# Performance work log

Hardware: AMD Instinct MI355X
Metric: run time of the kernel (lower is better)

## Reference

```python
import math
import jax, jax.numpy as jnp
from jax import lax
import numpy as np

D_MODEL = 1024
BATCH = 16
SEQ = 256
DEPTH = 2
DEC_BATCH = 2
DEC_SEQ = 1024
PAST_LEN = 512

GRID_W = 64
HEAD_DIM = 64
MIX_A = D_MODEL // 2
MIX_B = D_MODEL // 4
MIX_C = D_MODEL - MIX_A - MIX_B
N_HEADS_A = MIX_A // (2 * HEAD_DIM)
KEY_DIM_B = HEAD_DIM
VAL_DIM_B = HEAD_DIM
N_HEADS_B = MIX_B // VAL_DIM_B
N_HEADS_C = MIX_C // HEAD_DIM
N_KV_C = N_HEADS_C // 2
GQA_GROUP = N_HEADS_C // N_KV_C
D_FF = 4 * D_MODEL
Q_BLOCK = 128
CHUNK = 64
ROPE_THETA = 10000.0
ROPE_AXIS_PAIRS = HEAD_DIM // 4
ALPHA = (2 * DEPTH) ** 0.25
BETA = (8 * DEPTH) ** -0.25
LN_EPS = 1e-6
RMS_EPS = 1e-6
F_MIN = 1e-6
PROJ_SIZES = (MIX_A, MIX_A, MIX_A,
              N_HEADS_B * KEY_DIM_B, N_HEADS_B * KEY_DIM_B,
              N_HEADS_B * KEY_DIM_B,
              N_HEADS_B * VAL_DIM_B, N_HEADS_B * VAL_DIM_B,
              MIX_C, N_KV_C * HEAD_DIM, N_KV_C * HEAD_DIM)
N_IN = sum(PROJ_SIZES)


def _layernorm(x, g, b):
    xf = x.astype(jnp.float32)
    mu = jnp.mean(xf, axis=-1, keepdims=True)
    var = jnp.mean(jnp.square(xf - mu), axis=-1, keepdims=True)
    return ((xf - mu) * lax.rsqrt(var + LN_EPS)).astype(x.dtype) * g + b


def _rmsnorm(x, g):
    xf = x.astype(jnp.float32)
    y = xf * lax.rsqrt(jnp.mean(jnp.square(xf), axis=-1, keepdims=True) + RMS_EPS)
    return y.astype(x.dtype) * g


def _axial_rope_tables(n_tokens):
    rows = n_tokens // GRID_W
    row = jnp.repeat(jnp.arange(rows, dtype=jnp.float32), GRID_W)
    col = (jnp.arange(rows * GRID_W) % GRID_W).astype(jnp.float32)
    inv = ROPE_THETA ** (-jnp.arange(ROPE_AXIS_PAIRS, dtype=jnp.float32) / ROPE_AXIS_PAIRS)
    ang = jnp.concatenate([row[:, None] * inv, col[:, None] * inv], axis=-1)
    return jnp.cos(ang), jnp.sin(ang)


def _apply_rope(x, cos, sin):
    shp = x.shape
    bshape = (1, cos.shape[0]) + (1,) * (x.ndim - 3) + (cos.shape[1],)
    c, s = cos.reshape(bshape), sin.reshape(bshape)
    xf = x.astype(jnp.float32).reshape(shp[:-1] + (HEAD_DIM // 2, 2))
    x1, x2 = xf[..., 0], xf[..., 1]
    out = jnp.stack([x1 * c - x2 * s, x1 * s + x2 * c], axis=-1)
    return out.reshape(shp).astype(x.dtype)


def _query_block_sweep(fn, q):
    B, T = q.shape[:2]
    nb = T // Q_BLOCK
    qb = jnp.moveaxis(q.reshape((B, nb, Q_BLOCK) + q.shape[2:]), 1, 0)
    out = jnp.moveaxis(lax.map(fn, qb), 0, 1)
    return out.reshape((B, T) + out.shape[3:])


def _diff_attn_block(qb, k, v, lam):
    s = jnp.einsum('bqhmd,bkhmd->bhmqk', qb, k).astype(jnp.float32) * HEAD_DIM ** -0.5
    p = jax.nn.softmax(s, axis=-1)
    w = p[:, :, 0] - lam * p[:, :, 1]
    return jnp.einsum('bhqk,bkhe->bqhe', w.astype(v.dtype), v)


def _gqa_block(qb, k, v):
    s = jnp.einsum('bqngd,bknd->bngqk', qb, k).astype(jnp.float32) * HEAD_DIM ** -0.5
    p = jax.nn.softmax(s, axis=-1).astype(v.dtype)
    return jnp.einsum('bngqk,bknd->bqngd', p, v)


def _log_forget(x, lb):
    lb = lb.astype(jnp.float32)
    f = lb + (1.0 - lb) * jax.nn.sigmoid(x.astype(jnp.float32))
    return jnp.log(jnp.maximum(f, F_MIN))


def _hgrn2_scan(q, k, v, g, s0):
    B, T, H, DK = q.shape
    DV = v.shape[-1]
    nc = T // CHUNK

    def chunks(a):
        a = a.astype(jnp.float32).reshape((B, nc, CHUNK) + a.shape[2:])
        return jnp.moveaxis(a, 1, 0)

    causal = jnp.tril(jnp.ones((CHUNK, CHUNK), dtype=bool))[None, :, :, None, None]

    def step(S, xs):
        qc, kc, vc, gc = xs
        b = jnp.cumsum(gc, axis=1)
        o_inter = jnp.einsum('bthk,bhkv->bthv', qc * jnp.exp(b), S)
        diff = b[:, :, None] - b[:, None, :]
        decay = jnp.where(causal, jnp.exp(jnp.where(causal, diff, 0.0)), 0.0)
        attn = jnp.einsum('bthk,bshk,btshk->bths', qc, kc, decay)
        o_intra = jnp.einsum('bths,bshv->bthv', attn, vc)
        b_end = b[:, -1]
        S = jnp.exp(b_end)[..., None] * S + jnp.einsum(
            'bshk,bshv->bhkv', kc * jnp.exp(b_end[:, None] - b), vc)
        return S, o_inter + o_intra

    s_fin, o = lax.scan(step, s0.astype(jnp.float32), (chunks(q), chunks(k), chunks(v), chunks(g)))
    return jnp.moveaxis(o, 0, 1).reshape(B, T, H, DV), s_fin


def _token_mixer(h, lp, li, rope, ctx):
    B, T, _ = h.shape
    z = h @ lp['w_in']
    qa, ka, va, qb, fb_f, fb_b, ib, gb, qc, kc, vc = jnp.split(
        z, np.cumsum(PROJ_SIZES)[:-1].tolist(), axis=-1)
    qa = qa.reshape(B, T, N_HEADS_A, 2, HEAD_DIM)
    ka = ka.reshape(B, T, N_HEADS_A, 2, HEAD_DIM)
    va = va.reshape(B, T, N_HEADS_A, 2 * HEAD_DIM)
    qc = _rmsnorm(qc.reshape(B, T, N_HEADS_C, HEAD_DIM), lp['qnorm_g'])
    kc = _rmsnorm(kc.reshape(B, T, N_KV_C, HEAD_DIM), lp['knorm_g'])
    vc = vc.reshape(B, T, N_KV_C, HEAD_DIM)
    if ctx is None:
        ka_all, va_all, kc_all, vc_all = ka, va, kc, vc
        s0_f = s0_b = jnp.zeros((B, N_HEADS_B, KEY_DIM_B, VAL_DIM_B), jnp.float32)
    else:
        cos, sin = rope
        qa = _apply_rope(qa, cos, sin)
        qc = _apply_rope(qc, cos, sin)
        ka_all = jnp.concatenate([_apply_rope(ka, cos, sin), ctx[0]], axis=1)
        va_all = jnp.concatenate([va, ctx[1]], axis=1)
        kc_all = jnp.concatenate([_apply_rope(kc, cos, sin), ctx[2]], axis=1)
        vc_all = jnp.concatenate([vc, ctx[3]], axis=1)
        s0_f, s0_b = ctx[4], ctx[5]

    lam_init = 0.8 - 0.6 * math.exp(-0.3 * li)
    lam = (jnp.exp(jnp.sum(lp['lam_q1'].astype(jnp.float32) * lp['lam_k1'].astype(jnp.float32)))
           - jnp.exp(jnp.sum(lp['lam_q2'].astype(jnp.float32) * lp['lam_k2'].astype(jnp.float32)))
           + lam_init)
    oa = _query_block_sweep(lambda q: _diff_attn_block(q, ka_all, va_all, lam), qa)
    oa = _rmsnorm(oa, lp['subln_g']) * (1.0 - lam_init)

    g_f = _log_forget(fb_f, lp['lb_fwd']).reshape(B, T, N_HEADS_B, KEY_DIM_B)
    g_b = _log_forget(fb_b, lp['lb_bwd']).reshape(B, T, N_HEADS_B, KEY_DIM_B)
    qb = jax.nn.silu(qb).reshape(B, T, N_HEADS_B, KEY_DIM_B)
    vb = ib.reshape(B, T, N_HEADS_B, VAL_DIM_B)
    flip = lambda a: jnp.flip(a, axis=1)
    o_f, s_f = _hgrn2_scan(qb, -jnp.expm1(g_f), vb, g_f, s0_f)
    o_b, s_b = _hgrn2_scan(flip(qb), -jnp.expm1(flip(g_b)), flip(vb), flip(g_b), s0_b)
    ob = (o_f + flip(o_b)).astype(h.dtype)
    ob = _rmsnorm(ob, lp['gnorm_g']) * jax.nn.silu(gb.reshape(B, T, N_HEADS_B, VAL_DIM_B))

    oc = _query_block_sweep(lambda q: _gqa_block(q, kc_all, vc_all),
                            qc.reshape(B, T, N_KV_C, GQA_GROUP, HEAD_DIM))

    mixed = jnp.concatenate([oa.reshape(B, T, MIX_A), ob.reshape(B, T, MIX_B),
                             oc.reshape(B, T, MIX_C)], axis=-1)
    own = (ka, va, kc, vc, s_f.astype(h.dtype), s_b.astype(h.dtype))
    return mixed @ lp['w_out'], own


def _layer(x, mod, lp, li, rope, ctx):
    sh1, sc1, g1, sh2, sc2, g2 = jnp.split(mod, 6, axis=-1)
    m, own = _token_mixer(x * (1.0 + sc1) + sh1, lp, li, rope, ctx)
    x = _layernorm(ALPHA * x + g1 * m, lp['ln1_g'], lp['ln1_b'])
    hid = jnp.square(jax.nn.relu((x * (1.0 + sc2) + sh2) @ lp['w_ff1']))
    x = _layernorm(ALPHA * x + g2 * (hid @ lp['w_ff2']), lp['ln2_g'], lp['ln2_b'])
    return x, own


def setup_inputs(seed: int = 0) -> dict:
    key = jax.random.key(seed)
    ks = jax.random.split(key, 32)
    f32 = jnp.float32
    nrm = lambda k, shape, s=1.0: s * jax.random.normal(k, shape, f32)
    return {
        'x_prompt': nrm(ks[0], (BATCH, SEQ, D_MODEL)),
        'x_sample': nrm(ks[1], (DEC_BATCH, DEC_SEQ, D_MODEL)),
        'cache_a_k': nrm(ks[2], (DEC_BATCH, DEPTH, PAST_LEN, N_HEADS_A, 2, HEAD_DIM)),
        'cache_a_v': nrm(ks[3], (DEC_BATCH, DEPTH, PAST_LEN, N_HEADS_A, 2 * HEAD_DIM)),
        'cache_c_k': nrm(ks[4], (DEC_BATCH, DEPTH, PAST_LEN, N_KV_C, HEAD_DIM)),
        'cache_c_v': nrm(ks[5], (DEC_BATCH, DEPTH, PAST_LEN, N_KV_C, HEAD_DIM)),
        'state_b_fwd': nrm(ks[6], (DEC_BATCH, DEPTH, N_HEADS_B, KEY_DIM_B, VAL_DIM_B)),
        'state_b_bwd': nrm(ks[7], (DEC_BATCH, DEPTH, N_HEADS_B, KEY_DIM_B, VAL_DIM_B)),
        'c': nrm(ks[8], (DEC_BATCH, D_MODEL)),
        'c_ctx': nrm(ks[9], (D_MODEL,)),
        'w_ada': nrm(ks[10], (DEPTH, D_MODEL, 6 * D_MODEL), 0.5 * D_MODEL ** -0.5),
        'b_ada': nrm(ks[11], (DEPTH, 6 * D_MODEL), 0.02),
        'w_in': nrm(ks[12], (DEPTH, D_MODEL, N_IN), D_MODEL ** -0.5),
        'w_out': nrm(ks[13], (DEPTH, MIX_A + MIX_B + MIX_C, D_MODEL), BETA * (MIX_A + MIX_B + MIX_C) ** -0.5),
        'lam_q1': nrm(ks[14], (DEPTH, HEAD_DIM), 0.1),
        'lam_k1': nrm(ks[15], (DEPTH, HEAD_DIM), 0.1),
        'lam_q2': nrm(ks[16], (DEPTH, HEAD_DIM), 0.1),
        'lam_k2': nrm(ks[17], (DEPTH, HEAD_DIM), 0.1),
        'subln_g': 1.0 + nrm(ks[18], (DEPTH, 2 * HEAD_DIM), 0.02),
        'lb_logits_fwd': nrm(ks[19], (DEPTH, N_HEADS_B * KEY_DIM_B), 0.5),
        'lb_logits_bwd': nrm(ks[20], (DEPTH, N_HEADS_B * KEY_DIM_B), 0.5),
        'gnorm_g': 1.0 + nrm(ks[21], (DEPTH, VAL_DIM_B), 0.02),
        'qnorm_g': 1.0 + nrm(ks[22], (DEPTH, HEAD_DIM), 0.02),
        'knorm_g': 1.0 + nrm(ks[23], (DEPTH, HEAD_DIM), 0.02),
        'ln1_g': 1.0 + nrm(ks[24], (DEPTH, D_MODEL), 0.02),
        'ln1_b': nrm(ks[25], (DEPTH, D_MODEL), 0.02),
        'ln2_g': 1.0 + nrm(ks[26], (DEPTH, D_MODEL), 0.02),
        'ln2_b': nrm(ks[27], (DEPTH, D_MODEL), 0.02),
        'w_ff1': nrm(ks[28], (DEPTH, D_MODEL, D_FF), D_MODEL ** -0.5),
        'w_ff2': nrm(ks[29], (DEPTH, D_FF, D_MODEL), BETA * D_FF ** -0.5),
    }


def reference(x_prompt, x_sample, cache_a_k, cache_a_v, cache_c_k, cache_c_v, state_b_fwd,
              state_b_bwd, c, c_ctx, w_ada, b_ada, w_in, w_out, lam_q1, lam_k1, lam_q2, lam_k2,
              subln_g, lb_logits_fwd, lb_logits_bwd, gnorm_g, qnorm_g, knorm_g, ln1_g, ln1_b,
              ln2_g, ln2_b, w_ff1, w_ff2):
    sm_f = jax.nn.softmax(lb_logits_fwd.astype(jnp.float32), axis=0)
    sm_b = jax.nn.softmax(lb_logits_bwd.astype(jnp.float32), axis=0)
# ... rest of the reference not shown
```

## Files before the change

kernel.hip:

```cpp
#include <hip/hip_runtime.h>
#include <hip/hip_cooperative_groups.h>
#include <stdint.h>
#include <stdio.h>
namespace cg = cooperative_groups;

#ifndef MULTI_LAUNCH
#define MULTI_LAUNCH 0
#endif

#define DI __device__ __forceinline__
typedef unsigned short u16;
using bf16x8 = __attribute__((ext_vector_type(8))) short;
using f32x4 = __attribute__((ext_vector_type(4))) float;
typedef __bf16 bf2_t __attribute__((ext_vector_type(2)));
typedef float f2_t __attribute__((ext_vector_type(2)));
typedef unsigned u32x4 __attribute__((ext_vector_type(4)));
typedef unsigned u32x2 __attribute__((ext_vector_type(2)));

constexpr int D = 1024, NTOK = 6144, NCTX = 4096, NIN = 3328, DFF = 4096;
constexpr float ALPHA = 1.41421356237309515f;
constexpr float LOG2E = 1.44269504088896341f;
constexpr int LDS_BYTES = 75776;
constexpr int NPHASE = 18;

// ... 159 lines not shown
    d.dst = (u16*)(p.ws + O_VTALAT) + ((size_t)(li * 2 + b) * 512 + ct * 64) * 1536 + 1024 + pt * 64; d.dstride = 1536;
  } else {
    t -= T_AV;
    int bl = t / 16, r = t % 16, pt = r / 2, ct = r % 2;
    int b = bl >> 1, li = bl & 1;
    d.src = p.in[5] + ((size_t)bl * 512 + pt * 64) * 128 + ct * 64; d.sstride = 128;
    d.dst = (u16*)(p.ws + O_VTCLAT) + ((size_t)(li * 2 + b) * 128 + ct * 64) * 1536 + 1024 + pt * 64; d.dstride = 1536;
  }
  return d;
}

DI void phase0(const P& p, char* smem) {
  constexpr int N_MOD = 192, N_ROPE = 8, N_AK = 256, N_CK = 64;
  constexpr int B_ROPE = N_MOD, B_AK = B_ROPE + N_ROPE, B_CK = B_AK + N_AK, B_T = B_CK + N_CK;
  constexpr int NTILES = 1664 + 512 + 2048 + 2048 + 256 + 64;
  for (int it = blockIdx.x; it < B_T; it += gridDim.x) {
    if (it < B_ROPE) p0_mod(p, it, smem);
    else if (it < B_AK) p0_rope(p, it - B_ROPE);
    else if (it < B_CK) p0_copyk(p, it - B_AK, true);
    else p0_copyk(p, it - B_CK, false);
  }
  float* tl = (float*)smem;
  const int tid = ltid();
  const int lr = tid >> 4, lc4 = tid & 15;
  const int c = tid >> 2, rs = tid & 3;
  int t = blockIdx.x;
  f32x4 v[4];
  TDesc cur;
  if (t < NTILES) {
    cur = tdesc(p, t);
#pragma unroll
    for (int i = 0; i < 4; ++i) v[i] = *(const f32x4*)(cur.src + (size_t)(lr + 16 * i) * cur.sstride + lc4 * 4);
  }
  while (t < NTILES) {
    __syncthreads();
#pragma unroll
    for (int i = 0; i < 4; ++i) {
      float* q = tl + (lr + 16 * i) * 65 + lc4 * 4;
      q[0] = v[i].x; q[1] = v[i].y; q[2] = v[i].z; q[3] = v[i].w;
    }
    const int tn = t + gridDim.x;
    TDesc nxt = cur;
    if (tn < NTILES) {
      nxt = tdesc(p, tn);
#pragma unroll
      for (int i = 0; i < 4; ++i) v[i] = *(const f32x4*)(nxt.src + (size_t)(lr + 16 * i) * nxt.sstride + lc4 * 4);
    }
    __syncthreads();
    u32x4 o0, o1;
    {
      const float* q = tl + (rs * 16) * 65 + c;
      o0.x = pack2(q[0 * 65], q[1 * 65]);   o0.y = pack2(q[2 * 65], q[3 * 65]);
      o0.z = pack2(q[4 * 65], q[5 * 65]);   o0.w = pack2(q[6 * 65], q[7 * 65]);
      o1.x = pack2(q[8 * 65], q[9 * 65]);   o1.y = pack2(q[10 * 65], q[11 * 65]);
      o1.z = pack2(q[12 * 65], q[13 * 65]); o1.w = pack2(q[14 * 65], q[15 * 65]);
    }
    u32x4* dp = (u32x4*)(cur.dst + (size_t)c * cur.dstride + rs * 16);
    dp[0] = o0;
    dp[1] = o1;
    cur = nxt;
    t = tn;
  }
}

struct GA {
  const float* alo;
  const float* ahi;
  const float* stats;
  const float* lng;
  const float* lnb;
  const float* mods;
  int sc_off, sh_off;
  const u16* a16;
  const u16* bt;
  int K, N;
  float* xout;
  float* sout;
  u16* hid;
};

DI void epi_inproj(const P& p, int li, f32x4 (&acc)[4][4], int R0, int C0);


template <int EPI>
DI void gemm_tile(const P& p, const GA& g, int li, int m0, int n0, char* smem, u32x4 (&ra0)[4], u32x4 (&rb0)[4],
                  u32x4 (&ra1)[4], u32x4 (&rb1)[4], bool primed, int nm0, int nn0) {
  const int tid = ltid(), lane = tid & 63, wid = tid >> 6, wr = wid >> 1, wc = wid & 1;
  const int l16 = lane & 15, q4 = lane >> 4;
  u16* sA0 = (u16*)smem;
  u16* sB0 = sA0 + 128 * 72;
  u16* sA1 = sB0 + 128 * 72;
  u16* sB1 = sA1 + 128 * 72;
  float2* sStat = (float2*)(smem + 73728);
  const int K = g.K;
  const int rtype = (m0 < NCTX) ? 0 : 1 + ((m0 - NCTX) >> 10);
  const float* modv = g.mods + rtype * 6144;
  const float* fsrc = (m0 < NCTX) ? g.alo + (size_t)m0 * 1024 : g.ahi + (size_t)(m0 - NCTX) * 1024;

  if (!primed) {
    const unsigned goff_ = (unsigned)(tid >> 3) * (unsigned)g.K + (unsigned)(tid & 7) * 8u;
    const u16* ab_ = g.a16 + (size_t)m0 * g.K;
    const u16* bb_ = g.bt + (size_t)n0 * g.K;
#pragma unroll
    for (int i = 0; i < 4; ++i) {
      ra0[i] = *(const u32x4*)(ab_ + (size_t)(32 * i) * g.K + goff_);
      rb0[i] = *(const u32x4*)(bb_ + (size_t)(32 * i) * g.K + goff_);
    }
    __builtin_amdgcn_sched_barrier(0);
#pragma unroll
    for (int i = 0; i < 4; ++i) {
      ra1[i] = *(const u32x4*)(ab_ + (size_t)(32 * i) * g.K + 64 + goff_);
      rb1[i] = *(const u32x4*)(bb_ + (size_t)(32 * i) * g.K + 64 + goff_);
    }
    __builtin_amdgcn_sched_barrier(0);
  }
  __syncthreads();
  if constexpr (EPI == 1 || EPI == 3) {
    if (g.stats != nullptr && tid < 128) {
      const float4* sp = (const float4*)(g.stats + (size_t)(m0 + tid) * 32);
      float s1 = 0.f, s2 = 0.f;
#pragma unroll
      for (int i = 0; i < 8; ++i) {
        float4 v = sp[i];
        s1 += v.x + v.z;
        s2 += v.y + v.w;
      }
      float mu = s1 * (1.f / 1024.f);
      float var = s2 * (1.f / 1024.f) - mu * mu;
      sStat[tid] = make_float2(mu, rsqrtf(fmaxf(var, 0.f) + 1e-6f));
    }
  }

  f32x4 acc[4][4];
#pragma unroll
  for (int i = 0; i < 4; ++i)
#pragma unroll
    for (int j = 0; j < 4; ++j) acc[i][j] = f32x4{0.f, 0.f, 0.f, 0.f};

  const unsigned goff = (unsigned)(tid >> 3) * (unsigned)K + (unsigned)(tid & 7) * 8u;
  const unsigned loff = (unsigned)(tid >> 3) * 72u + (unsigned)(tid & 7) * 8u;
  const u16* abase = g.a16 + (size_t)m0 * K;
  const u16* bbase = g.bt + (size_t)n0 * K;
#define GLOAD(RA, RB, KT)                                                        \
  _Pragma("unroll") for (int i = 0; i < 4; ++i) {                                \
    RA[i] = *(const u32x4*)(abase + (size_t)(32 * i) * K + (KT) * 64 + goff);    \
    RB[i] = *(const u32x4*)(bbase + (size_t)(32 * i) * K + (KT) * 64 + goff);    \
  }
#define LSTORE(SA, SB, RA, RB)                                                   \
  _Pragma("unroll") for (int i = 0; i < 4; ++i) {                                \
    *(u32x4*)(SA + 32 * i * 72 + loff) = RA[i];                                  \
    *(u32x4*)(SB + 32 * i * 72 + loff) = RB[i];                                  \
  }
#define COMPUTE(SA, SB)                                                          \
  _Pragma("unroll") for (int s = 0; s < 2; ++s) {                                \
    bf16x8 af[4], bfr[4];                                                        \
    _Pragma("unroll") for (int i = 0; i < 4; ++i) {                              \
      af[i] = *(const bf16x8*)(SA + (wr * 64 + i * 16 + l16) * 72 + s * 32 + q4 * 8);  \
      bfr[i] = *(const bf16x8*)(SB + (wc * 64 + i * 16 + l16) * 72 + s * 32 + q4 * 8); \
    }                                                                            \
    _Pragma("unroll") for (int i = 0; i < 4; ++i)                                \
      _Pragma("unroll") for (int j = 0; j < 4; ++j) acc[i][j] = MFMA16(af[i], bfr[j], acc[i][j]); \
    __builtin_amdgcn_sched_barrier(0);                                           \
  }

  const int nk = K >> 6;
#define SB0 __builtin_amdgcn_sched_barrier(0)
  LSTORE(sA0, sB0, ra0, rb0);
  SB0;
  GLOAD(ra0, rb0, 2);
  SB0;
  __syncthreads();
#pragma unroll 1
  for (int kt = 0; kt < nk - 4; kt += 2) {
    SB0;
    LSTORE(sA1, sB1, ra1, rb1);
    SB0;
    GLOAD(ra1, rb1, kt + 3);
    SB0;
    COMPUTE(sA0, sB0);
    __syncthreads();
    SB0;
    LSTORE(sA0, sB0, ra0, rb0);
    SB0;
    GLOAD(ra0, rb0, kt + 4);
    SB0;
    COMPUTE(sA1, sB1);
    __syncthreads();
  }
  SB0;
  LSTORE(sA1, sB1, ra1, rb1);
  SB0;
  GLOAD(ra1, rb1, nk - 1);
  SB0;
  COMPUTE(sA0, sB0);
  __syncthreads();
  const u16* nabase = g.a16 + (size_t)nm0 * K;
  const u16* nbbase = g.bt + (size_t)nn0 * K;
  SB0;
  LSTORE(sA0, sB0, ra0, rb0);
  SB0;
  _Pragma("unroll") for (int i = 0; i < 4; ++i) {
    ra0[i] = *(const u32x4*)(nabase + (size_t)(32 * i) * K + goff);
    rb0[i] = *(const u32x4*)(nbbase + (size_t)(32 * i) * K + goff);
  }
  SB0;
  COMPUTE(sA1, sB1);
  __syncthreads();
  SB0;
  LSTORE(sA1, sB1, ra1, rb1);
  SB0;
  _Pragma("unroll") for (int i = 0; i < 4; ++i) {
    ra1[i] = *(const u32x4*)(nabase + (size_t)(32 * i) * K + 64 + goff);
    rb1[i] = *(const u32x4*)(nbbase + (size_t)(32 * i) * K + 64 + goff);
  }
  SB0;
  COMPUTE(sA0, sB0);
  __syncthreads();
  SB0;
  COMPUTE(sA1, sB1);
#undef GLOAD
#undef LSTORE
#undef COMPUTE
#undef SB0
  asm volatile("" ::: "memory");

  const int R0 = m0 + wr * 64, C0 = n0 + wc * 64;
  if constexpr (EPI == 0) {
    epi_inproj(p, li, acc, R0, C0);
  } else if constexpr (EPI == 1) {
    float gate[4], lg[4], lb[4];
#pragma unroll
    for (int j = 0; j < 4; ++j) {
      int col = C0 + j * 16 + l16;
      gate[j] = modv[g.sc_off + col];
      lg[j] = g.stats ? g.lng[col] : 1.f;
      lb[j] = g.stats ? g.lnb[col] : 0.f;
    }
    float xr[4][4][4];
#pragma unroll
    for (int i = 0; i < 4; ++i)
#pragma unroll
      for (int r = 0; r < 4; ++r)
#pragma unroll
        for (int j = 0; j < 4; ++j)
          xr[i][r][j] = fsrc[(size_t)(wr * 64 + i * 16 + q4 * 4 + r) * 1024 + C0 + j * 16 + l16];
#pragma unroll
    for (int i = 0; i < 4; ++i) {
#pragma unroll
      for (int r = 0; r < 4; ++r) {
        int lrow = wr * 64 + i * 16 + q4 * 4 + r;
        float mu = 0.f, rs = 1.f;
        if (g.stats != nullptr) {
          float2 st = sStat[lrow];
          mu = st.x;
          rs = st.y;
        }
        float s1 = 0.f, s2 = 0.f;
#pragma unroll
        for (int j = 0; j < 4; ++j) {
          int col = C0 + j * 16 + l16;
          float x = xr[i][r][j];
          x = (x - mu) * rs * lg[j] + lb[j];
          float v = ALPHA * x + gate[j] * acc[i][j][r];
          g.xout[(size_t)(m0 + lrow) * 1024 + col] = v;
          s1 += v;
          s2 += v * v;
        }
        s1 = red16(s1);
        s2 = red16(s2);
        if (l16 == 0) *(float2*)(g.sout + (size_t)(m0 + lrow) * 32 + (C0 >> 6) * 2) = make_float2(s1, s2);
      }
    }
  } else {
    float* sC = (float*)smem;
    __syncthreads();
#pragma unroll
    for (int i = 0; i < 4; ++i)
#pragma unroll
      for (int j = 0; j < 4; ++j)
#pragma unroll
        for (int r = 0; r < 4; ++r) sC[(wr * 64 + i * 16 + q4 * 4 + r) * 132 + wc * 64 + j * 16 + l16] = acc[i][j][r];
    __syncthreads();
    if constexpr (EPI == 3) {
      const int hl = lane & 31, rsel = lane >> 5;
      const int col = n0 + hl * 4;
      const f32x4 gate4 = *(const f32x4*)(modv + g.sc_off + col);
      f32x4 lg4 = {1.f, 1.f, 1.f, 1.f}, lb4 = {0.f, 0.f, 0.f, 0.f};
      if (g.stats != nullptr) {
        lg4 = *(const f32x4*)(g.lng + col);
        lb4 = *(const f32x4*)(g.lnb + col);
      }
#pragma unroll 4
      for (int pp = 0; pp < 16; ++pp) {
        const int lrow = pp * 8 + wid * 2 + rsel;
        f32x4 a = *(const f32x4*)(sC + lrow * 132 + hl * 4);
        f32x4 x = *(const f32x4*)(fsrc + (size_t)lrow * 1024 + col);
        float mu = 0.f, rs = 1.f;
        if (g.stats != nullptr) {
          float2 st = sStat[lrow];
          mu = st.x;
          rs = st.y;
        }
        x = (x - mu) * rs * lg4 + lb4;
        f32x4 v = ALPHA * x + gate4 * a;
        *(f32x4*)(g.xout + (size_t)(m0 + lrow) * 1024 + col) = v;
        float s1 = (v.x + v.y) + (v.z + v.w);
        float s2 = (v.x * v.x + v.y * v.y) + (v.z * v.z + v.w * v.w);
        s1 = red16(s1);
        s2 = red16(s2);
        if ((lane & 15) == 0) *(float2*)(g.sout + (size_t)(m0 + lrow) * 32 + ((n0 >> 6) + (hl >> 4)) * 2) = make_float2(s1, s2);
      }
    } else {
#pragma unroll
      for (int pp = 0; pp < 8; ++pp) {
        const int idx = tid + 256 * pp;
        const int lrow = idx >> 4, c8 = idx & 15;
        f32x4 a0 = *(const f32x4*)(sC + lrow * 132 + c8 * 8);
        f32x4 a1 = *(const f32x4*)(sC + lrow * 132 + c8 * 8 + 4);
        a0.x = fmaxf(a0.x, 0.f); a0.y = fmaxf(a0.y, 0.f); a0.z = fmaxf(a0.z, 0.f); a0.w = fmaxf(a0.w, 0.f);
        a1.x = fmaxf(a1.x, 0.f); a1.y = fmaxf(a1.y, 0.f); a1.z = fmaxf(a1.z, 0.f); a1.w = fmaxf(a1.w, 0.f);
        u32x4 o;
        o.x = pack2(a0.x * a0.x, a0.y * a0.y);
        o.y = pack2(a0.z * a0.z, a0.w * a0.w);
        o.z = pack2(a1.x * a1.x, a1.y * a1.y);
        o.w = pack2(a1.z * a1.z, a1.w * a1.w);
        *(u32x4*)(g.hid + (size_t)(m0 + lrow) * DFF + n0 + c8 * 8) = o;
      }
    }
  }
}

DI void epi_inproj(const P& p, int li, f32x4 (&acc)[4][4], int R0, int C0) {
  const int lane = ltid() & 63, l16 = lane & 15, q4 = lane >> 4;
  const int seg = C0 >> 6;
  const bool lat = R0 >= NCTX;
  const float2* rope = (const float2*)(p.ws + O_ROPE);
  int b, tb;
  if (!lat) { b = R0 >> 8; tb = R0 & 255; } else { b = (R0 - NCTX) >> 10; tb = (R0 - NCTX) & 1023; }

  enum { T_QA, T_KA, T_VA, T_QB, T_FF, T_FB, T_IB, T_GB, T_QC, T_KC, T_VC };
  int type, cbase;
  if (seg < 8) { type = T_QA; cbase = seg * 64; }
  else if (seg < 16) { type = T_KA; cbase = (seg - 8) * 64; }
  else if (seg < 24) { type = T_VA; cbase = (seg - 16) * 64; }
  else if (seg < 28) { type = T_QB; cbase = (seg - 24) * 64; }
  else if (seg < 32) { type = T_FF; cbase = (seg - 28) * 64; }
  else if (seg < 36) { type = T_FB; cbase = (seg - 32) * 64; }
  else if (seg < 40) { type = T_IB; cbase = (seg - 36) * 64; }
  else if (seg < 44) { type = T_GB; cbase = (seg - 40) * 64; }
  else if (seg < 48) { type = T_QC; cbase = (seg - 44) * 64; }
  else if (seg < 50) { type = T_KC; cbase = (seg - 48) * 64; }
  else { type = T_VC; cbase = (seg - 50) * 64; }

  if (type == T_QC || type == T_KC) {
    const float* gv = (type == T_QC ? p.in[22] : p.in[23]) + li * 64;
    float gj[4];
#pragma unroll
    for (int j = 0; j < 4; ++j) gj[j] = gv[j * 16 + l16];
#pragma unroll
    for (int i = 0; i < 4; ++i)
#pragma unroll
      for (int r = 0; r < 4; ++r) {
        float ss = 0.f;
#pragma unroll
// ... 40 lines not shown
  if (type == T_QA || type == T_KA || type == T_QC || type == T_KC) {
    u16* dst;
    int W;
    size_t rowbase;
    if (type == T_QA) { dst = (u16*)(p.ws + O_QA); W = 512; rowbase = (size_t)R0 * 512; }
    else if (type == T_QC) { dst = (u16*)(p.ws + O_QC); W = 256; rowbase = (size_t)R0 * 256; }
    else if (type == T_KA) {
      W = 512;
      if (!lat) { dst = (u16*)(p.ws + O_KACTX); rowbase = (size_t)R0 * 512; }
      else { dst = (u16*)(p.ws + O_KALAT); rowbase = ((size_t)(li * 2 + b) * 1536 + tb) * 512; }
    } else {
      W = 128;
      if (!lat) { dst = (u16*)(p.ws + O_KCCTX); rowbase = (size_t)R0 * 128; }
      else { dst = (u16*)(p.ws + O_KCLAT); rowbase = ((size_t)(li * 2 + b) * 1536 + tb) * 128; }
    }
#pragma unroll
    for (int i = 0; i < 4; ++i)
#pragma unroll
      for (int r = 0; r < 4; ++r) {
        size_t base = rowbase + (size_t)(i * 16 + q4 * 4 + r) * W + cbase;
#pragma unroll
        for (int j = 0; j < 4; ++j) dst[base + j * 16 + l16] = f2bf(acc[i][j][r]);
      }
  } else if (type == T_VA || type == T_VC) {
    u16* dst;
    int L;
    size_t hb;
    if (type == T_VA) {
      int h = cbase >> 7, dv0 = cbase & 127;
      if (!lat) { dst = (u16*)(p.ws + O_VTACTX); L = 256; hb = ((size_t)(b * 4 + h) * 128 + dv0) * 256; }
      else { dst = (u16*)(p.ws + O_VTALAT); L = 1536; hb = ((size_t)((li * 2 + b) * 4 + h) * 128 + dv0) * 1536; }
    } else {
      int n = cbase >> 6;
      if (!lat) { dst = (u16*)(p.ws + O_VTCCTX); L = 256; hb = ((size_t)(b * 2 + n) * 64) * 256; }
      else { dst = (u16*)(p.ws + O_VTCLAT); L = 1536; hb = ((size_t)((li * 2 + b) * 2 + n) * 64) * 1536; }
    }
#pragma unroll
    for (int i = 0; i < 4; ++i)
#pragma unroll
      for (int j = 0; j < 4; ++j) {
        uint2 o;
        o.x = pack2(acc[i][j][0], acc[i][j][1]);
        o.y = pack2(acc[i][j][2], acc[i][j][3]);
        *(uint2*)(dst + hb + (size_t)(j * 16 + l16) * L + tb + i * 16 + q4 * 4) = o;
      }
  } else {
    float* dst;
    if (type == T_QB) dst = (float*)(p.ws + O_HQ);
    else if (type == T_FF) dst = (float*)(p.ws + O_HGF);
    else if (type == T_FB) dst = (float*)(p.ws + O_HGB);
    else if (type == T_IB) dst = (float*)(p.ws + O_HI);
    else dst = (float*)(p.ws + O_HSG);
    float lbv[4] = {0.f, 0.f, 0.f, 0.f};
    if ((type == T_FF || type == T_FB) && li == 1) {
      const float* lg = (type == T_FF) ? p.in[19] : p.in[20];
#pragma unroll
      for (int j = 0; j < 4; ++j) {
        int c = cbase + j * 16 + l16;
        lbv[j] = 1.f / (1.f + expf(lg[c] - lg[256 + c]));
      }
    }
#pragma unroll
    for (int i = 0; i < 4; ++i)
#pragma unroll
      for (int r = 0; r < 4; ++r) {
        size_t base = (size_t)(R0 + i * 16 + q4 * 4 + r) * 256 + cbase;
#pragma unroll
        for (int j = 0; j < 4; ++j) {
          float v = acc[i][j][r];
          float o;
          if (type == T_QB || type == T_GB) o = v * __frcp_rn(1.f + __expf(-v));
          else if (type == T_IB) o = v;
          else {
            float sg = __frcp_rn(1.f + __expf(-v));
            float f = lbv[j] + (1.f - lbv[j]) * sg;
            o = __logf(fmaxf(f, 1e-6f));
          }
          dst[base + j * 16 + l16] = o;
        }
      }
  }
}

template <int EPI>
DI void gemm_phase(const P& p, const GA& g, int li, char* smem) {
  const int NT = g.N >> 7;
  const int xcd = blockIdx.x & 7, lb = blockIdx.x >> 3, nlb = gridDim.x >> 3;
  if (lb >= nlb) return;
  u32x4 ra0[4], rb0[4], ra1[4], rb1[4];
  bool primed = false;
  for (int t = lb; t < 6 * NT; t += nlb) {
    int mt = xcd * 6 + t % 6, nt = t / 6;
    const int tn = (t + nlb < 6 * NT) ? t + nlb : t;
    const int nmt = xcd * 6 + tn % 6, nnt = tn / 6;
    gemm_tile<EPI>(p, g, li, mt * 128, nt * 128, smem, ra0, rb0, ra1, rb1, primed, nmt * 128, nnt * 128);
    primed = true;
  }
}


template <int KW, int DV>
DI void attn_gload(const u16* Kb, int kstride, const u16* VT, int L, int kb, int tid, u32x4 (&kr)[KW / 32], u32x4 (&vr)[DV / 32]) {
  constexpr int KPR = 256 / (KW / 8);
  const unsigned koff = (unsigned)(tid / (KW / 8)) * (unsigned)kstride + (unsigned)(tid % (KW / 8)) * 8u;
  const unsigned voff = (unsigned)(tid >> 3) * (unsigned)L + (unsigned)(tid & 7) * 8u;
#pragma unroll
  for (int i = 0; i < KW / 32; ++i) {
    const u16* kbp = Kb + (size_t)(kb * 64 + KPR * i) * kstride;
    kr[i] = *(const u32x4*)(kbp + koff);
  }
#pragma unroll
  for (int i = 0; i < DV / 32; ++i) {
    const u16* vbp = VT + (size_t)(32 * i) * L + kb * 64;
    vr[i] = *(const u32x4*)(vbp + voff);
  }
}
template <int KW, int DV>
DI void attn_lstore(u16* sK, u16* sV, int tid, const u32x4 (&kr)[KW / 32], const u32x4 (&vr)[DV / 32]) {
  constexpr int KS = KW + 8;
#pragma unroll
  for (int i = 0; i < KW / 32; ++i) {
    int idx = tid + 256 * i;
    int key = idx / (KW / 8), cc = idx % (KW / 8);
    *(u32x4*)(sK + key * KS + cc * 8) = kr[i];
  }
#pragma unroll
  for (int i = 0; i < DV / 32; ++i) {
    int idx = tid + 256 * i;
    int row = idx >> 3, cc = idx & 7;
    *(u32x4*)(sV + row * 72 + cc * 8) = vr[i];
  }
}

template <int KW, int DV, int NQ>
DI void attn_compute(const u16* sK, const u16* sV, int kfo, int l16, int q4, const bf16x8 (&qf)[NQ][2],
                     f32x4 (&o)[NQ][DV / 16], float (&m)[NQ], float (&l)[NQ]) {
  constexpr int KS = KW + 8, NDT = DV / 16;
  const float c = 0.125f * LOG2E;
  f32x4 st[NQ][4];
#pragma unroll
  for (int kt = 0; kt < 4; ++kt) {
    const u16* kp = sK + (kt * 16 + l16) * KS + kfo + q4 * 8;
    bf16x8 k0 = *(const bf16x8*)kp;
    bf16x8 k1 = *(const bf16x8*)(kp + 32);
#pragma unroll
    for (int q = 0; q < NQ; ++q) {
      f32x4 z = {0.f, 0.f, 0.f, 0.f};
      z = MFMA16(k0, qf[q][0], z);
      st[q][kt] = MFMA16(k1, qf[q][1], z);
    }
  }
#pragma unroll
  for (int q = 0; q < NQ; ++q) {
    float bm = st[q][0][0];
#pragma unroll
    for (int kt = 0; kt < 4; ++kt)
#pragma unroll
      for (int r = 0; r < 4; ++r) bm = fmaxf(bm, st[q][kt][r]);
    bm = fmaxf(bm, shx(bm, 16));
    bm = fmaxf(bm, shx(bm, 32));
    const float mn = fmaxf(m[q], bm);
    const float alpha = ex2((m[q] - mn) * c);
    m[q] = mn;
    float ps = 0.f;
#pragma unroll
    for (int kt = 0; kt < 4; ++kt)
#pragma unroll
      for (int r = 0; r < 4; ++r) {
        float pv = ex2((st[q][kt][r] - mn) * c);
        st[q][kt][r] = pv;
        ps += pv;
      }
    l[q] = l[q] * alpha + ps;
#pragma unroll
    for (int d = 0; d < NDT; ++d) {
      o[q][d][0] *= alpha; o[q][d][1] *= alpha; o[q][d][2] *= alpha; o[q][d][3] *= alpha;
    }
  }
// ... 565 lines not shown
#pragma unroll
    for (int s = 1; s < 16; s <<= 1) { s1 += shx(s1, s); s2 += shx(s2, s); }
    s1 = __shfl(s1, 0, 64);
    s2 = __shfl(s2, 0, 64);
    float mu = s1 * (1.f / 1024.f);
    float rs = rsqrtf(fmaxf(s2 * (1.f / 1024.f) - mu * mu, 0.f) + 1e-6f);
    float* out = p.out + (row < NCTX ? OUT_YP + (size_t)row * 1024 : OUT_YS + (size_t)(row - NCTX) * 1024);
    float4 xv[4], gv[4], bv[4];
#pragma unroll
    for (int i = 0; i < 4; ++i) {
      int c = (lane + 64 * i) * 4;
      xv[i] = *(const float4*)(X + (size_t)row * 1024 + c);
      gv[i] = *(const float4*)(g + c);
      bv[i] = *(const float4*)(bb + c);
    }
#pragma unroll
    for (int i = 0; i < 4; ++i) {
      int c = (lane + 64 * i) * 4;
      float4 x = xv[i];
      float4 gg = gv[i];
      float4 b4 = bv[i];
      *(float4*)(out + c) = make_float4((x.x - mu) * rs * gg.x + b4.x, (x.y - mu) * rs * gg.y + b4.y,
                                         (x.z - mu) * rs * gg.z + b4.z, (x.w - mu) * rs * gg.w + b4.w);
    }
  }
}

DI void run_phase(const P& p, int ph, char* smem, int sub = 0) {
  if (ph == 0) { phase0(p, smem); return; }
  if (ph == NPHASE - 1) { final_ln(p); return; }
  const int li = (ph - 1) >> 3, s = (ph - 1) & 7;
  float* XPRE1 = (float*)(p.ws + O_XPRE1);
  float* XPRE2 = (float*)(p.ws + O_XPRE2);
  float* ST1 = (float*)(p.ws + O_ST1);
  float* ST2 = (float*)(p.ws + O_ST2);
  GA g;
  g.mods = (const float*)(p.ws + O_MODS) + li * 3 * 6144;
  g.a16 = (const u16*)(p.ws + O_ABF); g.xout = nullptr; g.sout = nullptr; g.hid = nullptr;
  g.alo = nullptr; g.ahi = nullptr; g.stats = nullptr; g.lng = nullptr; g.lnb = nullptr; g.sc_off = 0; g.sh_off = 0;
  const float* xin_lo = li == 0 ? p.in[0] : XPRE2;
  const float* xin_hi = li == 0 ? p.in[1] : XPRE2 + (size_t)NCTX * 1024;
  const float* xin_st = li == 0 ? nullptr : ST2;
  const float* xin_g = p.in[26] + (li == 0 ? 0 : (li - 1) * 1024);
  const float* xin_b = p.in[27] + (li == 0 ? 0 : (li - 1) * 1024);
  if (s == 0) {
    ln_apply(p, xin_lo, xin_hi, xin_st, xin_g, xin_b, g.mods, 1024, 0);
  } else if (s == 1) {
    g.bt = (const u16*)(p.ws + O_WTIN) + (size_t)li * NIN * D; g.K = D; g.N = NIN;
    gemm_phase<0>(p, g, li, smem);
  } else if (s == 2) {
    if (gridDim.x == 512 && sub == 0) {
      const int b = blockIdx.x;
      if (b < 128) {
        attnA_item(p, li, b, smem);
      } else if (b < 192) {
        attnC_item(p, li, b - 128, smem);
        h1_item(p, b - 128, smem);
      } else {
        const int j = b - 192;
        h1_item(p, 64 + j, smem);
        h1_item(p, 64 + 320 + j, smem);
        if (j < 64) h1_item(p, 64 + 640 + j, smem);
        else attnA_item(p, li, 128 + (j - 64), smem);
      }
    } else {
      const int it_lo = sub == 2 ? 128 : (sub == 3 ? 192 : (sub == 4 ? 960 : 0)), it_hi = sub == 1 ? 128 : (sub == 2 ? 192 : (sub == 3 ? 960 : 1216));
      for (int it = it_lo + blockIdx.x; it < it_hi; it += gridDim.x) {
        if (it >= 192 && it < 960) h1_item(p, it - 192, smem);
        else if (it >= 128 && it < 192) attnC_item(p, li, it - 128, smem);
        else attnA_item(p, li, it < 128 ? it : it - 832, smem);
      }
    }
  } else if (s == 3) {
    for (int it = blockIdx.x; it < 512; it += gridDim.x) {
      if (it < 384) h2_item(p, li, it, smem);
      else attnC_item(p, li, it - 384 + 64, smem);
    }
  } else if (s == 4) {
    g.alo = xin_lo; g.ahi = xin_hi; g.stats = xin_st; g.lng = xin_g; g.lnb = xin_b;
    g.sc_off = 2048;
    g.a16 = (const u16*)(p.ws + O_MIXED);
    g.bt = (const u16*)(p.ws + O_WTOUT) + (size_t)li * D * D; g.K = D; g.N = D;
    g.xout = XPRE1; g.sout = ST1;
    gemm_phase<1>(p, g, li, smem);
  } else if (s == 5) {
    ln_apply(p, XPRE1, XPRE1 + (size_t)NCTX * 1024, ST1, p.in[24] + li * 1024, p.in[25] + li * 1024, g.mods, 4096, 3072);
  } else if (s == 6) {
    g.bt = (const u16*)(p.ws + O_WTFF1) + (size_t)li * DFF * D; g.K = D; g.N = DFF;
    g.hid = (u16*)(p.ws + O_HID);
    gemm_phase<2>(p, g, li, smem);
  } else {
    g.alo = XPRE1; g.ahi = XPRE1 + (size_t)NCTX * 1024; g.stats = ST1; g.lng = p.in[24] + li * 1024; g.lnb = p.in[25] + li * 1024;
    g.sc_off = 5120;
    g.a16 = (const u16*)(p.ws + O_HID);
    g.bt = (const u16*)(p.ws + O_WTFF2) + (size_t)li * D * DFF; g.K = DFF; g.N = D;
    g.xout = XPRE2; g.sout = ST2;
    gemm_phase<1>(p, g, li, smem);
  }
}

#define XB_TMO      128
#define XB_XCNT(j)  (256  + 64 * (j))
#define XB_XSUB(j)  (1280 + 64 * (j))
#define XB_XGEN(j)  (2304 + 64 * (j))
#define XB_TOP      3328
#define XB_TOPGEN   3392
#define XCD_BAR_WORDS 3456
#define XB_SPIN_CAP (1u << 20)
#define LAS __attribute__((address_space(3)))
DI unsigned xb_ld(unsigned* p) { return __hip_atomic_load(p, __ATOMIC_RELAXED, __HIP_MEMORY_SCOPE_AGENT); }
DI unsigned xb_add(unsigned* p, unsigned v) { return __hip_atomic_fetch_add(p, v, __ATOMIC_RELAXED, __HIP_MEMORY_SCOPE_AGENT); }
DI unsigned xb_xcc_id() { return (unsigned)__builtin_amdgcn_s_getreg((3 << 11) | 20) & 0xFu; }
#define XB_SPIN(cond, bar) do { unsigned _sp = 0; while (cond) { __builtin_amdgcn_s_sleep(1); \
    if ((++_sp & 255u) == 0u) { if (xb_ld(&(bar)[XB_TMO])) break; if (_sp > XB_SPIN_CAP) { atomicAdd(&(bar)[XB_TMO], 1u); break; } } } } while (0)
struct XcdBarrier { unsigned* bar; unsigned x; volatile LAS unsigned* st; };
DI XcdBarrier xcd_barrier_post(unsigned* bar, volatile LAS unsigned* st) {
  XcdBarrier b; b.bar = bar; b.x = xb_xcc_id(); b.st = st;
  if (threadIdx.x == 0) (void)xb_add(&bar[XB_XCNT(b.x)], 1u);
  return b;
}
DI void xcd_barrier_complete(unsigned* bar, unsigned x, unsigned& nloc, unsigned& nx) {
  const unsigned G = gridDim.x * gridDim.y * gridDim.z;
  unsigned sum, cnt, mine, sp = 0u;
  for (;;) {
    sum = 0u; cnt = 0u; mine = 0u;
#pragma unroll
    for (unsigned j = 0; j < 16; ++j) { const unsigned c = xb_ld(&bar[XB_XCNT(j)]); sum += c; cnt += (c > 0u) ? 1u : 0u; mine = (j == x) ? c : mine; }
    if (sum == G) break;
    __builtin_amdgcn_s_sleep(1);
    if ((++sp & 255u) == 0u) { if (xb_ld(&bar[XB_TMO])) break; if (sp > XB_SPIN_CAP) { atomicAdd(&bar[XB_TMO], 1u); break; } }
  }
  nloc = mine > 0u ? mine : 1u; nx = cnt > 0u ? cnt : 1u;
}
DI void xcd_barrier(const XcdBarrier& b) {
  asm volatile("s_waitcnt vmcnt(0)" ::: "memory");
  __syncthreads();
  if (threadIdx.x == 0) {
    unsigned* bar = b.bar;
    __builtin_amdgcn_s_waitcnt(0);
    unsigned nloc = b.st[0], nx = b.st[1];
    if (nloc == 0u) { xcd_barrier_complete(bar, b.x, nloc, nx); b.st[0] = nloc; b.st[1] = nx; }
    const unsigned old = xb_add(&bar[XB_XSUB(b.x)], 1u);
    const unsigned gen = old / nloc;
    if (old + 1u == (gen + 1u) * nloc) {
      __builtin_amdgcn_fence(__ATOMIC_RELEASE, "agent");
      asm volatile("s_waitcnt vmcnt(0)" ::: "memory");
      const unsigned og = xb_add(&bar[XB_TOP], 1u);
      const unsigned tg = og / nx;
      if (og + 1u == (tg + 1u) * nx) xb_add(&bar[XB_TOPGEN], 1u);
      else XB_SPIN(xb_ld(&bar[XB_TOPGEN]) == tg, bar);
      __builtin_amdgcn_fence(__ATOMIC_ACQUIRE, "agent");
      xb_add(&bar[XB_XGEN(b.x)], 1u);
      asm volatile("s_waitcnt vmcnt(0)" ::: "memory");
    } else {
      XB_SPIN(xb_ld(&bar[XB_XGEN(b.x)]) == gen, bar);
      __builtin_amdgcn_fence(__ATOMIC_ACQUIRE, "agent");
      asm volatile("s_waitcnt vmcnt(0)" ::: "memory");
    }
  }
  __syncthreads();
}
constexpr size_t O_BAR = O_END1;
static_assert(O_BAR + XCD_BAR_WORDS * 4 <= (size_t)256 * 1024 * 1024, "barrier words must fit");

#if !MULTI_LAUNCH
__global__ void __launch_bounds__(256, 2) mega_kernel(P p) {
  extern __shared__ __attribute__((aligned(16))) char smem[];
  cg::grid_group grid = cg::this_grid();
  if (p.ws == nullptr) grid.sync();
  if (threadIdx.x == 0) *(uint4*)(smem + LDS_BYTES - 16) = make_uint4(0u, 0u, 0u, 0u);
  __syncthreads();
  XcdBarrier xb = xcd_barrier_post((unsigned*)(p.ws + O_BAR), (volatile LAS unsigned*)(smem + LDS_BYTES - 16));
  run_phase(p, 0, smem); xcd_barrier(xb);
  run_phase(p, 1, smem); xcd_barrier(xb);
  run_phase(p, 2, smem); xcd_barrier(xb);
  run_phase(p, 3, smem); xcd_barrier(xb);
  run_phase(p, 4, smem); xcd_barrier(xb);
  run_phase(p, 5, smem); xcd_barrier(xb);
  run_phase(p, 6, smem); xcd_barrier(xb);
  run_phase(p, 7, smem); xcd_barrier(xb);
// ... 59 lines not shown
```

Measured before the change: 882.4 us.

## Use 96-row GEMM tiles for residual-epilogue projections and raise MFMA priority

Templates the GEMM tile on the number of 16-row MFMA sub-tiles per wave and runs the output projection and FF2 GEMMs with 96x128 tiles instead of 128x128. This yields 64 tiles per N column instead of 48, giving more tiles to spread across the persistent grid for these N=1024 GEMMs. The residual epilogue now resolves row type and gate per row, because a 96-row tile can straddle the context/latent boundary. It also wraps the MFMA loops in s_setprio, and accepts lower per-tile data reuse.

```diff
diff --git a/kernel.hip b/kernel.hip
--- a/kernel.hip
+++ b/kernel.hip
@@ -265,9 +265,11 @@
 DI void epi_inproj(const P& p, int li, f32x4 (&acc)[4][4], int R0, int C0);
 
 
-template <int EPI>
+template <int EPI, int MI = 4>
 DI void gemm_tile(const P& p, const GA& g, int li, int m0, int n0, char* smem, u32x4 (&ra0)[4], u32x4 (&rb0)[4],
                   u32x4 (&ra1)[4], u32x4 (&rb1)[4], bool primed, int nm0, int nn0) {
+  static_assert(MI == 4 || EPI == 1, "only the residual epilogue supports 96-row tiles");
+  constexpr int WM = MI * 16;
   const int tid = ltid(), lane = tid & 63, wid = tid >> 6, wr = wid >> 1, wc = wid & 1;
   const int l16 = lane & 15, q4 = lane >> 4;
   u16* sA0 = (u16*)smem;
@@ -286,20 +288,20 @@
     const u16* bb_ = g.bt + (size_t)n0 * g.K;
 #pragma unroll
     for (int i = 0; i < 4; ++i) {
-      ra0[i] = *(const u32x4*)(ab_ + (size_t)(32 * i) * g.K + goff_);
+      if (i < MI) ra0[i] = *(const u32x4*)(ab_ + (size_t)(32 * i) * g.K + goff_);
       rb0[i] = *(const u32x4*)(bb_ + (size_t)(32 * i) * g.K + goff_);
     }
     __builtin_amdgcn_sched_barrier(0);
 #pragma unroll
     for (int i = 0; i < 4; ++i) {
-      ra1[i] = *(const u32x4*)(ab_ + (size_t)(32 * i) * g.K + 64 + goff_);
+      if (i < MI) ra1[i] = *(const u32x4*)(ab_ + (size_t)(32 * i) * g.K + 64 + goff_);
       rb1[i] = *(const u32x4*)(bb_ + (size_t)(32 * i) * g.K + 64 + goff_);
     }
     __builtin_amdgcn_sched_barrier(0);
   }
   __syncthreads();
   if constexpr (EPI == 1 || EPI == 3) {
-    if (g.stats != nullptr && tid < 128) {
+    if (g.stats != nullptr && tid < 2 * WM) {
       const float4* sp = (const float4*)(g.stats + (size_t)(m0 + tid) * 32);
       float s1 = 0.f, s2 = 0.f;
 #pragma unroll
@@ -314,9 +316,9 @@
     }
   }
 
-  f32x4 acc[4][4];
-#pragma unroll
-  for (int i = 0; i < 4; ++i)
+  f32x4 acc[MI][4];
+#pragma unroll
+  for (int i = 0; i < MI; ++i)
 #pragma unroll
     for (int j = 0; j < 4; ++j) acc[i][j] = f32x4{0.f, 0.f, 0.f, 0.f};
 
@@ -326,23 +328,25 @@
   const u16* bbase = g.bt + (size_t)n0 * K;
 #define GLOAD(RA, RB, KT)                                                        \
   _Pragma("unroll") for (int i = 0; i < 4; ++i) {                                \
-    RA[i] = *(const u32x4*)(abase + (size_t)(32 * i) * K + (KT) * 64 + goff);    \
+    if (i < MI) RA[i] = *(const u32x4*)(abase + (size_t)(32 * i) * K + (KT) * 64 + goff); \
     RB[i] = *(const u32x4*)(bbase + (size_t)(32 * i) * K + (KT) * 64 + goff);    \
   }
 #define LSTORE(SA, SB, RA, RB)                                                   \
   _Pragma("unroll") for (int i = 0; i < 4; ++i) {                                \
-    *(u32x4*)(SA + 32 * i * 72 + loff) = RA[i];                                  \
+    if (i < MI) *(u32x4*)(SA + 32 * i * 72 + loff) = RA[i];                      \
     *(u32x4*)(SB + 32 * i * 72 + loff) = RB[i];                                  \
   }
 #define COMPUTE(SA, SB)                                                          \
   _Pragma("unroll") for (int s = 0; s < 2; ++s) {                                \
-    bf16x8 af[4], bfr[4];                                                        \
+    bf16x8 af[MI], bfr[4];                                                       \
     _Pragma("unroll") for (int i = 0; i < 4; ++i) {                              \
-      af[i] = *(const bf16x8*)(SA + (wr * 64 + i * 16 + l16) * 72 + s * 32 + q4 * 8);  \
+      if (i < MI) af[i] = *(const bf16x8*)(SA + (wr * WM + i * 16 + l16) * 72 + s * 32 + q4 * 8);  \
       bfr[i] = *(const bf16x8*)(SB + (wc * 64 + i * 16 + l16) * 72 + s * 32 + q4 * 8); \
     }                                                                            \
-    _Pragma("unroll") for (int i = 0; i < 4; ++i)                                \
+    __builtin_amdgcn_s_setprio(1);                                               \
+    _Pragma("unroll") for (int i = 0; i < MI; ++i)                               \
       _Pragma("unroll") for (int j = 0; j < 4; ++j) acc[i][j] = MFMA16(af[i], bfr[j], acc[i][j]); \
+    __builtin_amdgcn_s_setprio(0);                                               \
     __builtin_amdgcn_sched_barrier(0);                                           \
   }
 
@@ -383,7 +387,7 @@
   LSTORE(sA0, sB0, ra0, rb0);
   SB0;
   _Pragma("unroll") for (int i = 0; i < 4; ++i) {
-    ra0[i] = *(const u32x4*)(nabase + (size_t)(32 * i) * K + goff);
+    if (i < MI) ra0[i] = *(const u32x4*)(nabase + (size_t)(32 * i) * K + goff);
     rb0[i] = *(const u32x4*)(nbbase + (size_t)(32 * i) * K + goff);
   }
   SB0;
@@ -393,7 +397,7 @@
   LSTORE(sA1, sB1, ra1, rb1);
   SB0;
   _Pragma("unroll") for (int i = 0; i < 4; ++i) {
-    ra1[i] = *(const u32x4*)(nabase + (size_t)(32 * i) * K + 64 + goff);
+    if (i < MI) ra1[i] = *(const u32x4*)(nabase + (size_t)(32 * i) * K + 64 + goff);
     rb1[i] = *(const u32x4*)(nbbase + (size_t)(32 * i) * K + 64 + goff);
   }
   SB0;
@@ -407,31 +411,41 @@
 #undef SB0
   asm volatile("" ::: "memory");
 
-  const int R0 = m0 + wr * 64, C0 = n0 + wc * 64;
+  const int R0 = m0 + wr * WM, C0 = n0 + wc * 64;
   if constexpr (EPI == 0) {
-    epi_inproj(p, li, acc, R0, C0);
+    if constexpr (MI == 4) epi_inproj(p, li, acc, R0, C0);
   } else if constexpr (EPI == 1) {
-    float gate[4], lg[4], lb[4];
+    const int rtA = rtype;
+    const int mlast = m0 + 2 * WM - 1;
+    const int rtB = (mlast < NCTX) ? 0 : 1 + ((mlast - NCTX) >> 10);
+    const float* modvB = g.mods + rtB * 6144;
+    float gateA[4], gateB[4], lg[4], lb[4];
 #pragma unroll
     for (int j = 0; j < 4; ++j) {
       int col = C0 + j * 16 + l16;
-      gate[j] = modv[g.sc_off + col];
+      gateA[j] = modv[g.sc_off + col];
+      gateB[j] = modvB[g.sc_off + col];
       lg[j] = g.stats ? g.lng[col] : 1.f;
       lb[j] = g.stats ? g.lnb[col] : 0.f;
     }
-    float xr[4][4][4];
-#pragma unroll
-    for (int i = 0; i < 4; ++i)
-#pragma unroll
-      for (int r = 0; r < 4; ++r)
-#pragma unroll
-        for (int j = 0; j < 4; ++j)
-          xr[i][r][j] = fsrc[(size_t)(wr * 64 + i * 16 + q4 * 4 + r) * 1024 + C0 + j * 16 + l16];
-#pragma unroll
-    for (int i = 0; i < 4; ++i) {
+    float xr[MI][4][4];
+#pragma unroll
+    for (int i = 0; i < MI; ++i)
 #pragma unroll
       for (int r = 0; r < 4; ++r) {
-        int lrow = wr * 64 + i * 16 + q4 * 4 + r;
+        const int grow = m0 + wr * WM + i * 16 + q4 * 4 + r;
+        const float* rp = (grow < NCTX) ? g.alo + (size_t)grow * 1024 : g.ahi + (size_t)(grow - NCTX) * 1024;
+#pragma unroll
+        for (int j = 0; j < 4; ++j) xr[i][r][j] = rp[C0 + j * 16 + l16];
+      }
+#pragma unroll
+    for (int i = 0; i < MI; ++i) {
+#pragma unroll
+      for (int r = 0; r < 4; ++r) {
+        int lrow = wr * WM + i * 16 + q4 * 4 + r;
+        const int grow = m0 + lrow;
+        const int rt = (grow < NCTX) ? 0 : 1 + ((grow - NCTX) >> 10);
+        const bool useA = (rt == rtA);
         float mu = 0.f, rs = 1.f;
         if (g.stats != nullptr) {
           float2 st = sStat[lrow];
@@ -444,14 +458,14 @@
           int col = C0 + j * 16 + l16;
           float x = xr[i][r][j];
           x = (x - mu) * rs * lg[j] + lb[j];
-          float v = ALPHA * x + gate[j] * acc[i][j][r];
-          g.xout[(size_t)(m0 + lrow) * 1024 + col] = v;
+          float v = ALPHA * x + (useA ? gateA[j] : gateB[j]) * acc[i][j][r];
+          g.xout[(size_t)grow * 1024 + col] = v;
           s1 += v;
           s2 += v * v;
         }
         s1 = red16(s1);
         s2 = red16(s2);
-        if (l16 == 0) *(float2*)(g.sout + (size_t)(m0 + lrow) * 32 + (C0 >> 6) * 2) = make_float2(s1, s2);
+        if (l16 == 0) *(float2*)(g.sout + (size_t)grow * 32 + (C0 >> 6) * 2) = make_float2(s1, s2);
       }
     }
   } else {
@@ -462,7 +476,7 @@
 #pragma unroll
       for (int j = 0; j < 4; ++j)
 #pragma unroll
-        for (int r = 0; r < 4; ++r) sC[(wr * 64 + i * 16 + q4 * 4 + r) * 132 + wc * 64 + j * 16 + l16] = acc[i][j][r];
+        for (int r = 0; r < 4; ++r) if constexpr (MI == 4) sC[(wr * 64 + i * 16 + q4 * 4 + r) * 132 + wc * 64 + j * 16 + l16] = acc[i][j][r];
     __syncthreads();
     if constexpr (EPI == 3) {
       const int hl = lane & 31, rsel = lane >> 5;
@@ -669,18 +683,20 @@
   }
 }
 
-template <int EPI>
+template <int EPI, int MI = 4>
 DI void gemm_phase(const P& p, const GA& g, int li, char* smem) {
+  constexpr int BMT = MI * 32;
+  constexpr int MPX = NTOK / BMT / 8;
   const int NT = g.N >> 7;
   const int xcd = blockIdx.x & 7, lb = blockIdx.x >> 3, nlb = gridDim.x >> 3;
   if (lb >= nlb) return;
   u32x4 ra0[4], rb0[4], ra1[4], rb1[4];
   bool primed = false;
-  for (int t = lb; t < 6 * NT; t += nlb) {
-    int mt = xcd * 6 + t % 6, nt = t / 6;
-    const int tn = (t + nlb < 6 * NT) ? t + nlb : t;
-    const int nmt = xcd * 6 + tn % 6, nnt = tn / 6;
-    gemm_tile<EPI>(p, g, li, mt * 128, nt * 128, smem, ra0, rb0, ra1, rb1, primed, nmt * 128, nnt * 128);
+  for (int t = lb; t < MPX * NT; t += nlb) {
+    int mt = xcd * MPX + t % MPX, nt = t / MPX;
+    const int tn = (t + nlb < MPX * NT) ? t + nlb : t;
+    const int nmt = xcd * MPX + tn % MPX, nnt = tn / MPX;
+    gemm_tile<EPI, MI>(p, g, li, mt * BMT, nt * 128, smem, ra0, rb0, ra1, rb1, primed, nmt * BMT, nnt * 128);
     primed = true;
   }
 }
@@ -1412,7 +1428,7 @@
     g.a16 = (const u16*)(p.ws + O_MIXED);
     g.bt = (const u16*)(p.ws + O_WTOUT) + (size_t)li * D * D; g.K = D; g.N = D;
     g.xout = XPRE1; g.sout = ST1;
-    gemm_phase<1>(p, g, li, smem);
+    gemm_phase<1, 3>(p, g, li, smem);
   } else if (s == 5) {
     ln_apply(p, XPRE1, XPRE1 + (size_t)NCTX * 1024, ST1, p.in[24] + li * 1024, p.in[25] + li * 1024, g.mods, 4096, 3072);
   } else if (s == 6) {
@@ -1425,7 +1441,7 @@
     g.a16 = (const u16*)(p.ws + O_HID);
     g.bt = (const u16*)(p.ws + O_WTFF2) + (size_t)li * D * DFF; g.K = DFF; g.N = D;
     g.xout = XPRE2; g.sout = ST2;
-    gemm_phase<1>(p, g, li, smem);
+    gemm_phase<1, 3>(p, g, li, smem);
   }
 }
 
```

Result: faster. 850.9 us (-3.6%).
